# Performance work log

Hardware: AMD Instinct MI355X
Metric: run time of the kernel (lower is better)

## Reference

```python
"""Hybrid streaming-encoder residual block (1 layer), parallel head groups.

Inputs:  x (BATCH, SEQ, D_MODEL) float32 plus per-layer parameters (leading DEPTH axis).
Output:  (BATCH, SEQ, D_MODEL) float32.

Layer l:
  h   = RMSNorm_pre(x)
  [B | C | u | v] = h @ W_in            (one combined input projection)
  conv group : y_a = B * conv3_causal(C * u)       8 heads x 128 ch
  pool group : y_b = per-group Linear(mean_{trailing w}(v) - v), w in {2,4,8,16}
  per-head RMSNorm of each group, per-channel scale on pool group
  x = x + RMSNorm_post( concat(y_a, y_b) @ W_out )
  x = x + RMSNorm_post2( SwiGLU( RMSNorm_pre2(x) ) )
All mixing is causal in time (hence chunk-causal for CHUNK = 64).
"""
import jax, jax.numpy as jnp
from jax import lax

D_MODEL = 2048
BATCH = 2
SEQ = 8192
DEPTH = 1

D_MIX = D_MODEL
CONV_WIDTH = D_MIX // 2
CONV_HEADS = 8
CONV_HEAD_DIM = CONV_WIDTH // CONV_HEADS
CONV_K = 3
POOL_WIDTH = D_MIX - CONV_WIDTH
POOL_WINDOWS = (2, 4, 8, 16)
N_POOL_GROUPS = len(POOL_WINDOWS)
POOL_GROUP_DIM = POOL_WIDTH // N_POOL_GROUPS
IN_PROJ_WIDTH = 3 * CONV_WIDTH + POOL_WIDTH
D_FF = ((8 * D_MODEL // 3 + 255) // 256) * 256
EPS = 1e-6


def rms_norm(x, g):
    xf = x.astype(jnp.float32)
    y = xf * lax.rsqrt(jnp.mean(xf * xf, axis=-1, keepdims=True) + EPS)
    return (y * g.astype(jnp.float32)).astype(x.dtype)


def rms_norm_plain(x):
    xf = x.astype(jnp.float32)
    y = xf * lax.rsqrt(jnp.mean(xf * xf, axis=-1, keepdims=True) + EPS)
    return y.astype(x.dtype)


def short_conv_causal(u, w):
    """Depthwise causal conv over positions. u (B,S,C), w (CONV_K, C)."""
    c = u.shape[-1]
    rhs = w[:, None, :].astype(u.dtype)
    return lax.conv_general_dilated(
        u, rhs, window_strides=(1,), padding=[(CONV_K - 1, 0)],
        dimension_numbers=("NWC", "WIO", "NWC"), feature_group_count=c)


def multiscale_pool_causal(v):
    """Trailing-window mean minus the token itself, one window per channel group.
    v (B,S,POOL_WIDTH) -> (B,S,N_POOL_GROUPS,POOL_GROUP_DIM) float32."""
    bn, s, _ = v.shape
    vg = v.reshape(bn, s, N_POOL_GROUPS, POOL_GROUP_DIM).astype(jnp.float32)
    cs = jnp.cumsum(vg, axis=1)
    pos = jnp.arange(1, s + 1, dtype=jnp.float32)
    outs = []
    for gi, w in enumerate(POOL_WINDOWS):
        c = cs[:, :, gi]
        prev = jnp.pad(c, ((0, 0), (w, 0), (0, 0)))[:, :s]
        cnt = jnp.minimum(pos, float(w))[None, :, None]
        outs.append((c - prev) / cnt - vg[:, :, gi])
    return jnp.stack(outs, axis=2)


def setup_inputs(seed: int = 0) -> dict:
    key = jax.random.key(seed)
    ks = jax.random.split(key, 16)
    L = DEPTH

    def nrm(k, shape, fan_in):
        return jax.random.normal(k, shape, jnp.float32) * (fan_in ** -0.5)

    def gain(k, shape):
        return 1.0 + 0.05 * jax.random.normal(k, shape, jnp.float32)

    return {
        "x": jax.random.normal(ks[0], (BATCH, SEQ, D_MODEL), jnp.float32),
        "ln_mix_pre": gain(ks[1], (L, D_MODEL)),
        "w_in": nrm(ks[2], (L, D_MODEL, IN_PROJ_WIDTH), D_MODEL),
        "conv_w": nrm(ks[3], (L, CONV_K, CONV_WIDTH), CONV_K),
        "pool_w": nrm(ks[4], (L, N_POOL_GROUPS, POOL_GROUP_DIM, POOL_GROUP_DIM), POOL_GROUP_DIM),
        "pool_scale": gain(ks[5], (L, POOL_WIDTH)),
        "w_out": nrm(ks[6], (L, D_MIX, D_MODEL), D_MIX),
        "ln_mix_post": gain(ks[7], (L, D_MODEL)),
        "ln_ffn_pre": gain(ks[8], (L, D_MODEL)),
        "w_gate": nrm(ks[9], (L, D_MODEL, D_FF), D_MODEL),
        "w_up": nrm(ks[10], (L, D_MODEL, D_FF), D_MODEL),
        "w_down": nrm(ks[11], (L, D_FF, D_MODEL), D_FF),
        "ln_ffn_post": gain(ks[12], (L, D_MODEL)),
    }


def reference(x, ln_mix_pre, w_in, conv_w, pool_w, pool_scale, w_out, ln_mix_post,
              ln_ffn_pre, w_gate, w_up, w_down, ln_ffn_post):
    bn, s, _ = x.shape
    for l in range(DEPTH):
        h = rms_norm(x, ln_mix_pre[l])
        proj = jnp.einsum("bsd,de->bse", h, w_in[l])
        gate_b, gate_c, u, v = jnp.split(
            proj, [CONV_WIDTH, 2 * CONV_WIDTH, 3 * CONV_WIDTH], axis=-1)

        y_conv = gate_b * short_conv_causal(gate_c * u, conv_w[l])
        y_conv = rms_norm_plain(y_conv.reshape(bn, s, CONV_HEADS, CONV_HEAD_DIM))
        y_conv = y_conv.reshape(bn, s, CONV_WIDTH)

        pooled = multiscale_pool_causal(v).astype(v.dtype)
        y_pool = jnp.einsum("bsgc,gcd->bsgd", pooled, pool_w[l])
        y_pool = rms_norm_plain(y_pool).reshape(bn, s, POOL_WIDTH) * pool_scale[l]

        mixed = jnp.concatenate([y_conv, y_pool], axis=-1)
        mix_out = jnp.einsum("bse,ed->bsd", mixed, w_out[l])
        x = x + rms_norm(mix_out, ln_mix_post[l])

        hf = rms_norm(x, ln_ffn_pre[l])
        g = jnp.einsum("bsd,df->bsf", hf, w_gate[l])
        up = jnp.einsum("bsd,df->bsf", hf, w_up[l])
        ff = jnp.einsum("bsf,fd->bsd", jax.nn.silu(g) * up, w_down[l])
        x = x + rms_norm(ff, ln_ffn_post[l])
    return x
```

## Files before the change

kernel.hip:

```cpp
#include <hip/hip_runtime.h>
#include <cstdio>
#include <cstdint>
namespace pg8 {
#define PG8_LAS __attribute__((address_space(3)))
typedef unsigned short bf16_t;
typedef short bf16x8 __attribute__((ext_vector_type(8)));
typedef float f32x4 __attribute__((ext_vector_type(4)));
typedef unsigned u32x4 __attribute__((ext_vector_type(4)));
constexpr int BM = 256, BK = 64, HALF = 128, HTB = HALF * BK * 2  , STAGE_BYTES = 8 * HTB, NXCD = 8, WGM = 8;

__host__ __device__ __forceinline__ int lds_byte(int r, int c) { const int st = (r >> 4) * 2 + (c >> 5), rr = r & 15, cc = c & 31, ob = rr * 64 + cc * 2; return st * 1024 + (ob ^ (((ob >> 9) & 1) << 5)); }
__host__ __device__ __forceinline__ void stage_rc(int b, int& R, int& C) { const int st = b / 1024, sb = b % 1024, swz = sb ^ (((sb >> 9) & 1) << 5); R = (st >> 1) * 16 + swz / 64; C = (st & 1) * 32 + (swz % 64) / 2; }
__host__ __device__ __forceinline__ int perm32(int rho) { const int n = rho >> 4, i = rho & 15; return 8 * (i >> 2) + 4 * n + (i & 3); }

struct Unit { int pm, pn; };
struct Gemm { const bf16_t* A; const bf16_t* Bt; int M, N, K; int bdiv; };
__device__ __forceinline__ int btile(const Gemm& g, const Unit& u) { return u.pn + (g.bdiv ? (u.pm / g.bdiv) * (g.N / BM) : 0); }

struct StaticOrder {
    int nM, nN, nwg, G, c;
    __host__ __device__ void init(int M, int N, int G_, int c_) { nM = M / BM; nN = N / BM; nwg = nM * nN; G = G_; c = c_; }
    __host__ __device__ bool next(int i, Unit& u) const {
        const long L = (long)i * G + c; if (L >= nwg) return false;
        int wgid = (int)L; { const int q = nwg / NXCD, r = nwg % NXCD, xcd = wgid % NXCD, off = wgid / NXCD; wgid = (xcd < r ? xcd * (q + 1) : r * (q + 1) + (xcd - r) * q) + off; }
        const int nig = WGM * nN, gid = wgid / nig, fm = gid * WGM, gsz = (nM - fm) < WGM ? (nM - fm) : WGM;
        u.pm = fm + ((wgid % nig) % gsz); u.pn = (wgid % nig) / gsz; return true;
    }
    __device__ __forceinline__ void a_ready(const Unit&) const {}
    __device__ __forceinline__ void done(const Unit&) const {}
};

__device__ __forceinline__ unsigned cvt_pk_bf16(float lo, float hi) { unsigned r; asm volatile("v_cvt_pk_bf16_f32 %0, %1, %2" : "=v"(r) : "v"(lo), "v"(hi)); return r; }

struct EpiBf16 {
    static constexpr bool PERM = true, AFTER_DRAIN = false;
    bf16_t* O; int ldc;
    __device__ __forceinline__ void operator()(const f32x4 (&acc)[2][2][4][2], const Unit& u, int wr, int wc, int fr, int fq) const {
        const int row0 = u.pm * BM + wr * 64 + fr; const int col0 = u.pn * BM + wc * 32 + 8 * fq;
#pragma unroll
        for (int ai = 0; ai < 2; ++ai)
#pragma unroll
            for (int m = 0; m < 4; ++m) { bf16_t* rowp = O + (size_t)(row0 + ai * HALF + m * 16) * ldc + col0;
#pragma unroll
                for (int bj = 0; bj < 2; ++bj) { const f32x4 v0 = acc[ai][bj][m][0], v1 = acc[ai][bj][m][1];
                    u32x4 w; w.x = cvt_pk_bf16(v0[0], v0[1]); w.y = cvt_pk_bf16(v0[2], v0[3]); w.z = cvt_pk_bf16(v1[0], v1[1]); w.w = cvt_pk_bf16(v1[2], v1[3]);
                    *(u32x4*)(rowp + bj * HALF) = w; } }
    }
};

__device__ __forceinline__ float silu_mul(float g, float u) { const float e = __builtin_amdgcn_exp2f(g * -1.4426950408889634f); return g * __builtin_amdgcn_rcpf(1.0f + e) * u; }
struct EpiSwiGLU {
    static constexpr bool PERM = true, AFTER_DRAIN = false;
    bf16_t* O; int ldc;
    __device__ __forceinline__ void operator()(const f32x4 (&acc)[2][2][4][2], const Unit& u, int wr, int wc, int fr, int fq) const {
        const int row0 = u.pm * BM + wr * 64 + fr; const int col0 = u.pn * HALF + wc * 32 + 8 * fq;
#pragma unroll
        for (int ai = 0; ai < 2; ++ai)
#pragma unroll
            for (int m = 0; m < 4; ++m) { bf16_t* rowp = O + (size_t)(row0 + ai * HALF + m * 16) * ldc + col0;
                const f32x4 g0 = acc[ai][0][m][0], g1 = acc[ai][0][m][1], u0 = acc[ai][1][m][0], u1 = acc[ai][1][m][1];
                u32x4 w; w.x = cvt_pk_bf16(silu_mul(g0[0], u0[0]), silu_mul(g0[1], u0[1])); w.y = cvt_pk_bf16(silu_mul(g0[2], u0[2]), silu_mul(g0[3], u0[3]));
                w.z = cvt_pk_bf16(silu_mul(g1[0], u1[0]), silu_mul(g1[1], u1[1])); w.w = cvt_pk_bf16(silu_mul(g1[2], u1[2]), silu_mul(g1[3], u1[3]));
                *(u32x4*)rowp = w; }
    }
};

struct EpiF32Stat {
    static constexpr bool PERM = false, AFTER_DRAIN = false;
    float* O; int ldc; float* part;
    __device__ __forceinline__ void operator()(const f32x4 (&acc)[2][2][4][2], const Unit& u, int wr, int wc, int fr, int fq) const {
        const int col0 = u.pn * BM + wc * 32 + 4 * fq;
#pragma unroll
        for (int ai = 0; ai < 2; ++ai)
#pragma unroll
            for (int m = 0; m < 4; ++m) { const int r = u.pm * BM + ai * HALF + wr * 64 + m * 16 + fr; float* rowp = O + (size_t)r * ldc + col0; float s = 0.f;
#pragma unroll
                for (int bj = 0; bj < 2; ++bj)
#pragma unroll
                    for (int n = 0; n < 2; ++n) { const f32x4 v = acc[ai][bj][m][n]; *(f32x4*)(rowp + bj * HALF + n * 16) = v; s += (v[0] * v[0] + v[1] * v[1]) + (v[2] * v[2] + v[3] * v[3]); }
                s += __shfl_xor(s, 16); s += __shfl_xor(s, 32);
                if (fq == 0) part[(size_t)r * 32 + u.pn * 4 + wc] = s; }
    }
};

struct EpiPool {
    static constexpr bool PERM = true, AFTER_DRAIN = false;
    bf16_t* O; int ldc; const float* scale; PG8_LAS float* scr; float eps;
    __device__ __forceinline__ void operator()(const f32x4 (&acc)[2][2][4][2], const Unit& u, int wr, int wc, int fr, int fq) const {
        const int grp = u.pm >> 6, rb = u.pm & 63;
#pragma unroll
        for (int ai = 0; ai < 2; ++ai)
#pragma unroll
            for (int m = 0; m < 4; ++m) { float s = 0.f;
#pragma unroll
                for (int bj = 0; bj < 2; ++bj)
#pragma unroll
                    for (int n = 0; n < 2; ++n) { const f32x4 v = acc[ai][bj][m][n]; s += (v[0] * v[0] + v[1] * v[1]) + (v[2] * v[2] + v[3] * v[3]); }
                s += __shfl_xor(s, 16); s += __shfl_xor(s, 32);
                if (fq == 0) scr[(ai * HALF + wr * 64 + m * 16 + fr) * 4 + wc] = s;
                asm volatile("" ::: "memory"); }
        asm volatile("s_waitcnt lgkmcnt(0)" ::: "memory"); __builtin_amdgcn_s_barrier(); asm volatile("" ::: "memory");
        const int gc0 = grp * BM + wc * 32 + 8 * fq;
#pragma unroll
        for (int ai = 0; ai < 2; ++ai)
#pragma unroll
            for (int m = 0; m < 4; ++m) { const int rl = ai * HALF + wr * 64 + m * 16 + fr; const f32x4 p = *(const PG8_LAS f32x4*)(scr + rl * 4);
                const float rstd = __builtin_amdgcn_rsqf(((p[0] + p[1]) + (p[2] + p[3])) * (1.0f / 256.0f) + eps);
                bf16_t* rowp = O + (size_t)(rb * BM + rl) * ldc + 1024 + gc0;
#pragma unroll
                for (int bj = 0; bj < 2; ++bj) { const f32x4 s0 = *(const f32x4*)(scale + gc0 + bj * HALF), s1 = *(const f32x4*)(scale + gc0 + bj * HALF + 4);
                    const f32x4 v0 = acc[ai][bj][m][0] * rstd * s0, v1 = acc[ai][bj][m][1] * rstd * s1;
                    u32x4 w; w.x = cvt_pk_bf16(v0[0], v0[1]); w.y = cvt_pk_bf16(v0[2], v0[3]); w.z = cvt_pk_bf16(v1[0], v1[1]); w.w = cvt_pk_bf16(v1[2], v1[3]);
                    *(u32x4*)(rowp + bj * HALF) = w; }
                asm volatile("" ::: "memory"); }
        asm volatile("s_waitcnt lgkmcnt(0)" ::: "memory"); __builtin_amdgcn_s_barrier(); asm volatile("" ::: "memory");
    }
};

template <class Epi, class Sched, bool ALIGN_EPI = false, bool SP2 = false>
__device__ __forceinline__ void gemm_phase(PG8_LAS unsigned char* lds, const Gemm g, const Sched& S, const Epi& E) {
    const int tid = threadIdx.x, wid = __builtin_amdgcn_readfirstlane(tid >> 6), lane = tid & 63, wr = wid >> 2, wc = wid & 3, fr = lane & 15, fq = lane >> 4;
    const int K = g.K, nt = K / BK;
    unsigned voffA[2], voffB[2];
#pragma unroll
    for (int i = 0; i < 2; ++i) { int R, C; stage_rc(tid * 16 + i * 8192, R, C); const int Rb = Epi::PERM ? ((R & ~31) + perm32(R & 31)) : R;
        voffA[i] = (unsigned)(R * K + C) * 2u; voffB[i] = (unsigned)(Rb * K + C) * 2u; }
    const size_t kstep = (size_t)(BK * 2);
    const size_t hstep = (size_t)HALF * K * 2;
    const size_t tstep = 2 * hstep;
    const unsigned ldsw = (unsigned)wid * 1024u;
    const int aoff = lds_byte(wr * 64 + fr, fq * 8), boff = lds_byte(wc * 32 + fr, fq * 8);
#define PG8_SA(b, h) (((b) * 2 + (h)) * HTB)
#define PG8_SB(b, h) ((4 + (b) * 2 + (h)) * HTB)
#define PG8_STAGE(bufoff, gbase, voff) do { _Pragma("unroll") for (int _i = 0; _i < 2; ++_i) \
        __builtin_amdgcn_global_load_lds((const unsigned*)((const char*)(gbase) + (voff)[_i]), (PG8_LAS unsigned*)(lds + (bufoff) + ldsw + _i * 8192), 16, 0, 0); } while (0)
#define PG8_LDA(dst, b, h) do { _Pragma("unroll") for (int m = 0; m < 4; ++m) _Pragma("unroll") for (int k = 0; k < 2; ++k) dst[m][k] = *(const PG8_LAS bf16x8*)(lds + PG8_SA(b, h) + aoff + m * 2048 + k * 1024); } while (0)
#define PG8_LDB(dst, b, h) do { _Pragma("unroll") for (int n = 0; n < 2; ++n) _Pragma("unroll") for (int k = 0; k < 2; ++k) dst[n][k] = *(const PG8_LAS bf16x8*)(lds + PG8_SB(b, h) + boff + n * 2048 + k * 1024); } while (0)
#define PG8_MMA(ai, bj, At, Bt) do { __builtin_amdgcn_s_setprio(1); _Pragma("unroll") for (int m = 0; m < 4; ++m) _Pragma("unroll") for (int n = 0; n < 2; ++n) _Pragma("unroll") for (int k = 0; k < 2; ++k) \
        acc[ai][bj][m][n] = __builtin_amdgcn_mfma_f32_16x16x32_bf16(Bt[n][k], At[m][k], acc[ai][bj][m][n], 0, 0, 0); __builtin_amdgcn_s_setprio(0); } while (0)
#define PG8_WAIT_V(n) asm volatile("s_waitcnt vmcnt(" #n ")" ::: "memory")
#define PG8_WAIT_L(n) asm volatile("s_waitcnt lgkmcnt(" #n ")" ::: "memory")
#define PG8_BAR __builtin_amdgcn_s_barrier()
#define PG8_SCHED __builtin_amdgcn_sched_barrier(0)
    Unit cur, nxt; int ui = 0;
    if (!S.next(0, cur)) return;
    f32x4 acc[2][2][4][2];
#pragma unroll
    for (int a = 0; a < 2; ++a)
#pragma unroll
        for (int b = 0; b < 2; ++b)
#pragma unroll
            for (int m = 0; m < 4; ++m)
#pragma unroll
                for (int n = 0; n < 2; ++n) acc[a][b][m][n] = (f32x4){0.f, 0.f, 0.f, 0.f};
    bf16x8 At[4][2], B0[2][2], B1[2][2];
    const char* cA = (const char*)g.A + (size_t)cur.pm * tstep; const char* cB = (const char*)g.Bt + (size_t)btile(g, cur) * tstep;
    S.a_ready(cur);
    if constexpr (SP2) {
        PG8_STAGE(PG8_SB(0, 0), cB, voffB); PG8_STAGE(PG8_SB(0, 1), cB + hstep, voffB); PG8_STAGE(PG8_SA(0, 0), cA, voffA); PG8_STAGE(PG8_SA(0, 1), cA + hstep, voffA);
        if (wr == 1) PG8_BAR;
        PG8_WAIT_V(2); PG8_BAR;
        PG8_STAGE(PG8_SB(1, 0), cB + kstep, voffB); PG8_STAGE(PG8_SA(1, 0), cA + kstep, voffA); PG8_STAGE(PG8_SB(1, 1), cB + hstep + kstep, voffB);
        PG8_WAIT_V(6); PG8_BAR;
    } else {
        PG8_STAGE(PG8_SB(0, 0), cB, voffB); PG8_STAGE(PG8_SA(0, 0), cA, voffA); PG8_STAGE(PG8_SB(0, 1), cB + hstep, voffB); PG8_STAGE(PG8_SA(0, 1), cA + hstep, voffA);
        if (wr == 1) PG8_BAR;
        PG8_WAIT_V(4); PG8_BAR;
        PG8_STAGE(PG8_SB(1, 0), cB + kstep, voffB); PG8_STAGE(PG8_SA(1, 0), cA + kstep, voffA); PG8_STAGE(PG8_SB(1, 1), cB + hstep + kstep, voffB);
        PG8_WAIT_V(6); PG8_BAR;
    }
    for (;;) {
        const bool has_next = S.next(ui + 1, nxt);
        const char* nA = has_next ? (const char*)g.A + (size_t)nxt.pm * tstep : cA; const char* nB = has_next ? (const char*)g.Bt + (size_t)btile(g, nxt) * tstep : cB;
        for (int t = 0; t < nt; t += 2) {
            const bool last = (t == nt - 2);
            const char* a1 = cA + (size_t)(t + 1) * kstep;
            const char* a2 = last ? nA : cA + (size_t)(t + 2) * kstep; const char* b2 = last ? nB : cB + (size_t)(t + 2) * kstep;
            const char* a3 = a2 + kstep; const char* b3 = b2 + kstep;
            if (last && has_next) S.a_ready(nxt);
            if constexpr (SP2) {
            PG8_LDB(B0, 0, 0); PG8_LDB(B1, 0, 1); PG8_SCHED; PG8_LDA(At, 0, 0); PG8_STAGE(PG8_SA(1, 1), a1 + hstep, voffA);
            PG8_WAIT_V(8); PG8_WAIT_L(0); PG8_BAR; PG8_MMA(0, 0, At, B0); PG8_MMA(0, 1, At, B1); PG8_BAR; PG8_SCHED;
            PG8_LDA(At, 0, 1); PG8_STAGE(PG8_SB(0, 0), b2, voffB); PG8_STAGE(PG8_SB(0, 1), b2 + hstep, voffB); PG8_STAGE(PG8_SA(0, 0), a2, voffA);
            PG8_WAIT_V(8); PG8_WAIT_L(0); PG8_BAR; PG8_MMA(1, 0, At, B0); PG8_MMA(1, 1, At, B1); PG8_BAR; PG8_SCHED;
            PG8_LDB(B0, 1, 0); PG8_LDB(B1, 1, 1); PG8_SCHED; PG8_LDA(At, 1, 0); PG8_STAGE(PG8_SA(0, 1), a2 + hstep, voffA);
            PG8_WAIT_V(8); PG8_WAIT_L(0); PG8_BAR; PG8_MMA(0, 0, At, B0); PG8_MMA(0, 1, At, B1); PG8_BAR; PG8_SCHED;
            PG8_LDA(At, 1, 1); PG8_STAGE(PG8_SB(1, 0), b3, voffB); PG8_STAGE(PG8_SB(1, 1), b3 + hstep, voffB); PG8_STAGE(PG8_SA(1, 0), a3, voffA);
            PG8_WAIT_V(8); PG8_WAIT_L(0); PG8_BAR; PG8_MMA(1, 0, At, B0); PG8_MMA(1, 1, At, B1); PG8_BAR; PG8_SCHED;
            } else {
            PG8_LDB(B0, 0, 0); PG8_SCHED; PG8_LDA(At, 0, 0); PG8_STAGE(PG8_SA(1, 1), a1 + hstep, voffA);
            PG8_WAIT_L(8); PG8_BAR; PG8_WAIT_L(0); PG8_MMA(0, 0, At, B0); PG8_BAR; PG8_SCHED;
            PG8_LDB(B1, 0, 1); PG8_STAGE(PG8_SB(0, 0), b2, voffB);
            PG8_BAR; PG8_WAIT_L(0); PG8_MMA(0, 1, At, B1); PG8_BAR;
            PG8_LDA(At, 0, 1); PG8_STAGE(PG8_SA(0, 0), a2, voffA);
            PG8_BAR; PG8_WAIT_L(0); PG8_MMA(1, 0, At, B0); PG8_BAR; PG8_SCHED;
            PG8_STAGE(PG8_SB(0, 1), b2 + hstep, voffB);
            PG8_WAIT_V(6); PG8_BAR; PG8_MMA(1, 1, At, B1); PG8_BAR;
            PG8_LDB(B0, 1, 0); PG8_SCHED; PG8_LDA(At, 1, 0); PG8_STAGE(PG8_SA(0, 1), a2 + hstep, voffA);
            PG8_WAIT_L(8); PG8_BAR; PG8_WAIT_L(0); PG8_MMA(0, 0, At, B0); PG8_BAR; PG8_SCHED;
            PG8_LDB(B1, 1, 1); PG8_STAGE(PG8_SB(1, 0), b3, voffB);
            PG8_BAR; PG8_WAIT_L(0); PG8_MMA(0, 1, At, B1); PG8_BAR;
            PG8_LDA(At, 1, 1); PG8_STAGE(PG8_SA(1, 0), a3, voffA);
            PG8_BAR; PG8_WAIT_L(0); PG8_MMA(1, 0, At, B0); PG8_BAR; PG8_SCHED;
            PG8_STAGE(PG8_SB(1, 1), b3 + hstep, voffB);
            PG8_WAIT_V(6); PG8_BAR; PG8_MMA(1, 1, At, B1); PG8_BAR;
            }
        }
        if constexpr (ALIGN_EPI) { if (wr == 0) PG8_BAR; }
        if constexpr (!Epi::AFTER_DRAIN) { E(acc, cur, wr, wc, fr, fq); S.done(cur); }
        if (!has_next) break;
#pragma unroll
        for (int a = 0; a < 2; ++a)
#pragma unroll
            for (int b = 0; b < 2; ++b)
#pragma unroll
                for (int m = 0; m < 4; ++m)
#pragma unroll
                    for (int n = 0; n < 2; ++n) acc[a][b][m][n] = (f32x4){0.f, 0.f, 0.f, 0.f};
        cur = nxt; cA = nA; cB = nB; ++ui;
        if constexpr (ALIGN_EPI) { if (wr == 1) PG8_BAR; }
    }
    PG8_WAIT_V(0);
    if constexpr (!ALIGN_EPI) { if (wr == 0) PG8_BAR; }
    PG8_BAR;
    if constexpr (Epi::AFTER_DRAIN) { E.fused(acc, cur, wr, wc, fr, fq, lds, wid, lane); S.done(cur); }
#undef PG8_SA
#undef PG8_SB
#undef PG8_STAGE
#undef PG8_LDA
#undef PG8_LDB
#undef PG8_MMA
#undef PG8_WAIT_V
#undef PG8_WAIT_L
#undef PG8_BAR
#undef PG8_SCHED
}
}

#ifndef MK_MULTI
#define MK_MULTI 0
#endif
#ifndef REPEAT_MASK
#define REPEAT_MASK 0
#endif
#ifndef EXTRA_SYNCS
#define EXTRA_SYNCS 0
#endif
constexpr int NWAVES = 8;
constexpr int BATCH = 2, SEQ = 8192, D = 2048, CW = 1024, PW = 1024, NPROJ = 4096, FF = 5632;
constexpr int M = BATCH * SEQ;
constexpr float EPS = 1e-6f;
constexpr int NPHASE = 9;

constexpr size_t MiB = 1u << 20;
constexpr size_t WS_CTL = 0, CTL_ZERO_BYTES = 16384;
constexpr size_t WS_PART1 = 1 * MiB, WS_PART2 = 3 * MiB;
constexpr size_t WS_WD = 5 * MiB;
constexpr size_t WS_WIN = 27 * MiB;
constexpr size_t WS_WOUT = 43 * MiB;
constexpr size_t WS_WGU = 51 * MiB;
constexpr size_t WS_WPOOL = 95 * MiB;
constexpr size_t WS_H = 96 * MiB;
constexpr size_t WS_FF = 27 * MiB;
constexpr size_t WS_PROJ = 160 * MiB;
constexpr size_t WS_POOLED = 288 * MiB;
constexpr size_t WS_MIXED = 320 * MiB;
constexpr size_t WS_MIXOUT = 160 * MiB;
constexpr size_t WS_ACT = 160 * MiB;
constexpr size_t WS_END = 384 * MiB;
static_assert(WS_FF + (size_t)M * D * 4 <= WS_PROJ && WS_ACT + (size_t)M * FF * 2 <= WS_END && WS_WD + (size_t)D * FF * 2 <= WS_FF, "d_ws map");

constexpr int RING_BYTES = 131072, EPI_SCR_OFF = RING_BYTES, MISC_OFF = RING_BYTES + 4096, LDS_BYTES = 147456;

#define GAS __attribute__((address_space(1)))
#define LAS __attribute__((address_space(3)))
typedef unsigned short bf16;
typedef unsigned v4u __attribute__((ext_vector_type(4)));
typedef unsigned v2u __attribute__((ext_vector_type(2)));
typedef float f32x4 __attribute__((ext_vector_type(4)));
#define LDS_WAIT() asm volatile("s_waitcnt lgkmcnt(0)" ::: "memory")
__device__ __forceinline__ unsigned f2bf(float f) { unsigned u = __builtin_bit_cast(unsigned, f); return (u + 0x7fffu + ((u >> 16) & 1u)) >> 16; }
__device__ __forceinline__ unsigned pk2(float lo, float hi) { return f2bf(lo) | (f2bf(hi) << 16); }
__device__ __forceinline__ float bflo(unsigned w) { return __builtin_bit_cast(float, w << 16); }
__device__ __forceinline__ float bfhi(unsigned w) { return __builtin_bit_cast(float, w & 0xffff0000u); }
__device__ __forceinline__ float wave_sum(float v) {
#pragma unroll
    for (int o = 1; o < 64; o <<= 1) v += __shfl_xor(v, o);
    return v;
}

typedef GAS unsigned gu32;
#define RLX_AGENT __ATOMIC_RELAXED, __HIP_MEMORY_SCOPE_AGENT
#define XB_TMO      128
#define XB_XCNT(j)  (256  + 64 * (j))
#define XB_XSUB(j)  (1280 + 64 * (j))
#define XB_XGEN(j)  (2304 + 64 * (j))
#define XB_TOP      3328
#define XB_TOPGEN   3392
#define XCD_BAR_WORDS 3456
#define XB_SPIN_CAP (1u << 18)

__device__ __forceinline__ unsigned xb_ld(unsigned* p)              { return __hip_atomic_load(p, __ATOMIC_RELAXED, __HIP_MEMORY_SCOPE_AGENT); }
__device__ __forceinline__ unsigned xb_add(unsigned* p, unsigned v) { return __hip_atomic_fetch_add(p, v, __ATOMIC_RELAXED, __HIP_MEMORY_SCOPE_AGENT); }
__device__ __forceinline__ unsigned xb_xcc_id() { return (unsigned)__builtin_amdgcn_s_getreg((3 << 11) | 20) & 0xFu; }
#define XB_SPIN(cond, bar) do { unsigned _sp = 0; while (cond) { __builtin_amdgcn_s_sleep(1); \
    if ((++_sp & 255u) == 0u) { if (xb_ld(&(bar)[XB_TMO])) break; if (_sp > XB_SPIN_CAP) { atomicAdd(&(bar)[XB_TMO], 1u); break; } } } } while (0)

struct XcdBarrier {
    unsigned* bar; unsigned x;
    volatile LAS unsigned* st;
};

__device__ __forceinline__ XcdBarrier xcd_barrier_post(unsigned* bar, volatile LAS unsigned* st) {
    XcdBarrier b; b.bar = bar; b.x = xb_xcc_id(); b.st = st;
    if (threadIdx.x == 0) (void)xb_add(&bar[XB_XCNT(b.x)], 1u);
    return b;
}
__device__ __forceinline__ void xcd_barrier_complete(unsigned* bar, unsigned x, unsigned& nloc, unsigned& nx) {
    const unsigned G = gridDim.x * gridDim.y * gridDim.z;
    unsigned sum, cnt, mine, sp = 0u;
    for (;;) {
        sum = 0u; cnt = 0u; mine = 0u;
#pragma unroll
        for (unsigned j = 0; j < 16; ++j) { const unsigned c = xb_ld(&bar[XB_XCNT(j)]); sum += c; cnt += (c > 0u) ? 1u : 0u; mine = (j == x) ? c : mine; }
        if (sum == G) break;
        __builtin_amdgcn_s_sleep(1);
        if ((++sp & 255u) == 0u) { if (xb_ld(&bar[XB_TMO])) break; if (sp > XB_SPIN_CAP) { atomicAdd(&bar[XB_TMO], 1u); break; } }
    }
    nloc = mine > 0u ? mine : 1u; nx = cnt > 0u ? cnt : 1u;
}

__device__ __forceinline__ void xcd_barrier(const XcdBarrier& b) {
    asm volatile("s_waitcnt vmcnt(0)" ::: "memory");
    __syncthreads();
    if (threadIdx.x == 0) {
        unsigned* bar = b.bar;
        __builtin_amdgcn_s_waitcnt(0);
        unsigned nloc = b.st[0], nx = b.st[1];
        if (nloc == 0u) { xcd_barrier_complete(bar, b.x, nloc, nx); b.st[0] = nloc; b.st[1] = nx; }
        const unsigned old = xb_add(&bar[XB_XSUB(b.x)], 1u);
        const unsigned gen = old / nloc;
        if (old + 1u == (gen + 1u) * nloc) {
            __builtin_amdgcn_fence(__ATOMIC_RELEASE, "agent");
            asm volatile("s_waitcnt vmcnt(0)" ::: "memory");
            const unsigned og = xb_add(&bar[XB_TOP], 1u);
            const unsigned tg = og / nx;
            if (og + 1u == (tg + 1u) * nx) xb_add(&bar[XB_TOPGEN], 1u);
            else XB_SPIN(xb_ld(&bar[XB_TOPGEN]) == tg, bar);
            __builtin_amdgcn_fence(__ATOMIC_ACQUIRE, "agent");
            xb_add(&bar[XB_XGEN(b.x)], 1u);
            asm volatile("s_waitcnt vmcnt(0)" ::: "memory");
        } else {
            XB_SPIN(xb_ld(&bar[XB_XGEN(b.x)]) == gen, bar);
            __builtin_amdgcn_fence(__ATOMIC_ACQUIRE, "agent");
            asm volatile("s_waitcnt vmcnt(0)" ::: "memory");
        }
    }
    __syncthreads();
}

struct Frame {
    LAS unsigned char* lds;
    int tid, lane, wave, vcu, G;
    const float *x, *g_pre, *w_in, *conv_w, *pool_w, *pool_scale, *w_out, *g_post, *g_fpre, *w_gate, *w_up, *w_down, *g_fpost;
    float* out; unsigned char* ws;
};

template <int MODE>
__device__ __forceinline__ void p0_transpose_item(const float* W, int K, int N, bf16* WT, LAS float* scr, int item, int lane) {
    const int nblk = N / 32, kb = item / nblk, nb = item % nblk, k0 = 64 * kb, n0 = 32 * nb;
    const int drow0 = MODE == 0 ? n0 : ((n0 >> 7) * 256 + (n0 & 127) + (MODE == 2 ? 128 : 0));
#pragma unroll 8
    for (int i = 0; i < 32; ++i) { const int kk = 2 * i + (lane >> 5); scr[kk * 33 + (lane & 31)] = W[(size_t)(k0 + kk) * N + n0 + (lane & 31)]; }
    LDS_WAIT(); asm volatile("" ::: "memory");
    const int c = lane & 7;
#pragma unroll
    for (int j = 0; j < 4; ++j) { const int n = (lane >> 3) + 8 * j; const LAS float* s = scr + (8 * c) * 33 + n;
        v4u o; o.x = pk2(s[0 * 33], s[1 * 33]); o.y = pk2(s[2 * 33], s[3 * 33]); o.z = pk2(s[4 * 33], s[5 * 33]); o.w = pk2(s[6 * 33], s[7 * 33]);
        *(GAS v4u*)(WT + (size_t)(drow0 + n) * K + k0 + 8 * c) = o; }
    LDS_WAIT(); asm volatile("" ::: "memory");
}

__device__ __forceinline__ void p0_prologue(Frame& F) {
    LAS float* scr = (LAS float*)(F.lds + F.wave * 16384);
    const int gw = F.vcu * NWAVES + F.wave, NGW = F.G * NWAVES;
    unsigned char* ws = F.ws;
    constexpr int I_IN = (D / 64) * (NPROJ / 32), I_OUT = (D / 64) * (D / 32), I_G = (D / 64) * (FF / 32), I_D = (FF / 64) * (D / 32), I_P1 = (256 / 64) * (256 / 32), I_P = 4 * I_P1;
    constexpr int NITEMS = I_IN + I_OUT + 2 * I_G + I_D + I_P;
    for (int it = gw; it < NITEMS; it += NGW) {
        int r = it;
        if (r < I_IN) { p0_transpose_item<0>(F.w_in, D, NPROJ, (bf16*)(ws + WS_WIN), scr, r, F.lane); continue; } r -= I_IN;
        if (r < I_OUT) { p0_transpose_item<0>(F.w_out, D, D, (bf16*)(ws + WS_WOUT), scr, r, F.lane); continue; } r -= I_OUT;
        if (r < I_G) { p0_transpose_item<1>(F.w_gate, D, FF, (bf16*)(ws + WS_WGU), scr, r, F.lane); continue; } r -= I_G;
        if (r < I_G) { p0_transpose_item<2>(F.w_up, D, FF, (bf16*)(ws + WS_WGU), scr, r, F.lane); continue; } r -= I_G;
        if (r < I_D) { p0_transpose_item<0>(F.w_down, FF, D, (bf16*)(ws + WS_WD), scr, r, F.lane); continue; } r -= I_D;
        { const int g = r / I_P1; p0_transpose_item<0>(F.pool_w + (size_t)g * 65536, 256, 256, (bf16*)(ws + WS_WPOOL) + (size_t)g * 65536, scr, r % I_P1, F.lane); }
    }
    f32x4 gv[8];
#pragma unroll
    for (int j = 0; j < 8; ++j) gv[j] = ((const GAS f32x4*)F.g_pre)[F.lane + 64 * j];
    bf16* H = (bf16*)(ws + WS_H);
    for (int m = gw; m < M; m += NGW) {
        const GAS f32x4* xr = (const GAS f32x4*)(F.x + (size_t)m * D) + F.lane;
        f32x4 v[8]; float s = 0.f;
#pragma unroll
        for (int j = 0; j < 8; ++j) { v[j] = xr[64 * j]; s += (v[j].x * v[j].x + v[j].y * v[j].y) + (v[j].z * v[j].z + v[j].w * v[j].w); }
        const float rstd = 1.0f / sqrtf(wave_sum(s) * (1.0f / D) + EPS);
        GAS v2u* o8 = (GAS v2u*)(H + (size_t)m * D) + F.lane;
#pragma unroll
        for (int j = 0; j < 8; ++j) { const f32x4 y = v[j] * rstd * gv[j]; v2u w; w.x = pk2(y.x, y.y); w.y = pk2(y.z, y.w); o8[64 * j] = w; }
    }
}

__device__ __forceinline__ void unpack16(const bf16* p, float (&f)[16]) {
    const v4u a = *(const GAS v4u*)p, b = *((const GAS v4u*)p + 1);
    f[0] = bflo(a.x); f[1] = bfhi(a.x); f[2] = bflo(a.y); f[3] = bfhi(a.y); f[4] = bflo(a.z); f[5] = bfhi(a.z); f[6] = bflo(a.w); f[7] = bfhi(a.w);
    f[8] = bflo(b.x); f[9] = bfhi(b.x); f[10] = bflo(b.y); f[11] = bfhi(b.y); f[12] = bflo(b.z); f[13] = bfhi(b.z); f[14] = bflo(b.w); f[15] = bfhi(b.w);
}
__device__ __forceinline__ void pack16_store(bf16* p, const float (&f)[16]) {
    v4u a, b; a.x = pk2(f[0], f[1]); a.y = pk2(f[2], f[3]); a.z = pk2(f[4], f[5]); a.w = pk2(f[6], f[7]);
    b.x = pk2(f[8], f[9]); b.y = pk2(f[10], f[11]); b.z = pk2(f[12], f[13]); b.w = pk2(f[14], f[15]);
    *(GAS v4u*)p = a; *((GAS v4u*)p + 1) = b;
}
__device__ __forceinline__ void p2_mixer(Frame& F) {
    const int gw = F.vcu * NWAVES + F.wave, NGW = F.G * NWAVES, l = F.lane;
    const bf16* P = (const bf16*)(F.ws + WS_PROJ);
    bf16* MIX = (bf16*)(F.ws + WS_MIXED); bf16* PO = (bf16*)(F.ws + WS_POOLED);
    float w0[16], w1[16], w2[16];
#pragma unroll
    for (int i = 0; i < 16; ++i) { w0[i] = F.conv_w[0 * CW + 16 * l + i]; w1[i] = F.conv_w[1 * CW + 16 * l + i]; w2[i] = F.conv_w[2 * CW + 16 * l + i]; }
    const int wlen = 2 << (l >> 4);
    for (int chunk = gw; chunk < M / 8; chunk += NGW) {
        const int m0 = chunk * 8, t0 = m0 % SEQ;
        {
            float cu1[16], cu2[16];
#pragma unroll
            for (int i = 0; i < 16; ++i) { cu1[i] = 0.f; cu2[i] = 0.f; }
            if (t0 > 0) {
                float c[16], u[16];
                unpack16(P + (size_t)(m0 - 1) * NPROJ + CW + 16 * l, c); unpack16(P + (size_t)(m0 - 1) * NPROJ + 2 * CW + 16 * l, u);
#pragma unroll
                for (int i = 0; i < 16; ++i) cu1[i] = c[i] * u[i];
                unpack16(P + (size_t)(m0 - 2) * NPROJ + CW + 16 * l, c); unpack16(P + (size_t)(m0 - 2) * NPROJ + 2 * CW + 16 * l, u);
#pragma unroll
                for (int i = 0; i < 16; ++i) cu2[i] = c[i] * u[i];
            }
#pragma unroll 1
            for (int r = 0; r < 8; ++r) {
                const bf16* row = P + (size_t)(m0 + r) * NPROJ + 16 * l;
                float b[16], c[16], u[16], y[16];
                unpack16(row, b); unpack16(row + CW, c); unpack16(row + 2 * CW, u);
                float ss = 0.f;
#pragma unroll
                for (int i = 0; i < 16; ++i) { const float cu0 = c[i] * u[i]; y[i] = b[i] * (w0[i] * cu2[i] + w1[i] * cu1[i] + w2[i] * cu0); ss += y[i] * y[i]; cu2[i] = cu1[i]; cu1[i] = cu0; }
                ss += __shfl_xor(ss, 1); ss += __shfl_xor(ss, 2); ss += __shfl_xor(ss, 4);
                const float rstd = 1.0f / sqrtf(ss * (1.0f / 128.0f) + EPS);
#pragma unroll
                for (int i = 0; i < 16; ++i) y[i] *= rstd;
                pack16_store(MIX + (size_t)(m0 + r) * D + 16 * l, y);
            }
        }
        {
            const bf16* vcol = P + 3 * CW + 16 * l;
            float S[16];
#pragma unroll
            for (int i = 0; i < 16; ++i) S[i] = 0.f;
#pragma unroll 1
            for (int j = 1; j < 16; ++j) if (j < wlen && t0 - j >= 0) { float v[16]; unpack16(vcol + (size_t)(m0 - j) * NPROJ, v);
#pragma unroll
                for (int i = 0; i < 16; ++i) S[i] += v[i]; }
            bf16* orow = PO + ((size_t)(l >> 4) * M + m0) * 256 + 16 * (l & 15);
#pragma unroll 1
            for (int r = 0; r < 8; ++r) {
                const int t = t0 + r; float v[16], o[16]; unpack16(vcol + (size_t)(m0 + r) * NPROJ, v);
                const int cnt = (t + 1) < wlen ? (t + 1) : wlen; const float inv = 1.0f / (float)cnt;
#pragma unroll
                for (int i = 0; i < 16; ++i) { S[i] += v[i]; o[i] = S[i] * inv - v[i]; }
                pack16_store(orow + (size_t)r * 256, o);
                if (t - wlen + 1 >= 0) { float q[16]; unpack16(vcol + (size_t)(m0 + r - wlen + 1) * NPROJ, q);
#pragma unroll
                    for (int i = 0; i < 16; ++i) S[i] -= q[i]; }
            }
        }
    }
}

__device__ __forceinline__ void p5_resnorm(Frame& F) {
    const int gw = F.vcu * NWAVES + F.wave, NGW = F.G * NWAVES, l = F.lane;
    const float* MO = (const float*)(F.ws + WS_MIXOUT); const float* part = (const float*)(F.ws + WS_PART1); bf16* H = (bf16*)(F.ws + WS_H);
    f32x4 g1[8], g2[8];
#pragma unroll
    for (int j = 0; j < 8; ++j) { g1[j] = ((const GAS f32x4*)F.g_post)[l + 64 * j]; g2[j] = ((const GAS f32x4*)F.g_fpre)[l + 64 * j]; }
    for (int m = gw; m < M; m += NGW) {
        const float p = l < 32 ? part[(size_t)m * 32 + l] : 0.f;
        const float rstd1 = 1.0f / sqrtf(wave_sum(p) * (1.0f / D) + EPS);
        const GAS f32x4* xr = (const GAS f32x4*)(F.x + (size_t)m * D) + l; const GAS f32x4* mr = (const GAS f32x4*)(MO + (size_t)m * D) + l;
        GAS f32x4* orow = (GAS f32x4*)(F.out + (size_t)m * D) + l;
        f32x4 v[8]; float s = 0.f;
#pragma unroll
        for (int j = 0; j < 8; ++j) { v[j] = xr[64 * j] + mr[64 * j] * rstd1 * g1[j]; orow[64 * j] = v[j]; s += (v[j].x * v[j].x + v[j].y * v[j].y) + (v[j].z * v[j].z + v[j].w * v[j].w); }
        const float rstd2 = 1.0f / sqrtf(wave_sum(s) * (1.0f / D) + EPS);
        GAS v2u* o8 = (GAS v2u*)(H + (size_t)m * D) + l;
#pragma unroll
        for (int j = 0; j < 8; ++j) { const f32x4 y = v[j] * rstd2 * g2[j]; v2u w; w.x = pk2(y.x, y.y); w.y = pk2(y.z, y.w); o8[64 * j] = w; }
    }
}
__device__ __forceinline__ void p8_final(Frame& F) {
    const int gw = F.vcu * NWAVES + F.wave, NGW = F.G * NWAVES, l = F.lane;
    const float* FFO = (const float*)(F.ws + WS_FF); const float* part = (const float*)(F.ws + WS_PART2);
    f32x4 g3[8];
#pragma unroll
    for (int j = 0; j < 8; ++j) g3[j] = ((const GAS f32x4*)F.g_fpost)[l + 64 * j];
    for (int m = gw; m < M; m += NGW) {
        const float p = l < 32 ? part[(size_t)m * 32 + l] : 0.f;
        const float rstd = 1.0f / sqrtf(wave_sum(p) * (1.0f / D) + EPS);
        const GAS f32x4* fr = (const GAS f32x4*)(FFO + (size_t)m * D) + l; GAS f32x4* orow = (GAS f32x4*)(F.out + (size_t)m * D) + l;
#pragma unroll
        for (int j = 0; j < 8; ++j) orow[64 * j] = orow[64 * j] + fr[64 * j] * rstd * g3[j];
    }
}

struct Args { const float* in[13]; float* out; unsigned char* ws; int ph_lo, ph_hi; };
__global__ void __launch_bounds__(NWAVES * 64, 2) mk_fwd(Args args) {
    extern __shared__ __attribute__((aligned(16))) unsigned char lds[];
    Frame F;
    F.lds = (LAS unsigned char*)lds;
    F.tid = threadIdx.x; F.lane = F.tid & 63; F.wave = __builtin_amdgcn_readfirstlane(F.tid >> 6);
    F.G = gridDim.x; { const int bx = blockIdx.x; F.vcu = (F.G % 8 == 0) ? (bx % 8) * (F.G / 8) + bx / 8 : bx; }
    F.x = args.in[0]; F.g_pre = args.in[1]; F.w_in = args.in[2]; F.conv_w = args.in[3]; F.pool_w = args.in[4]; F.pool_scale = args.in[5]; F.w_out = args.in[6];
    F.g_post = args.in[7]; F.g_fpre = args.in[8]; F.w_gate = args.in[9]; F.w_up = args.in[10]; F.w_down = args.in[11]; F.g_fpost = args.in[12];
    F.out = args.out; F.ws = args.ws;
    unsigned char* ws = args.ws;
    const int lo = args.ph_lo, hi = args.ph_hi;
#ifdef ONLY_PHASE
#define IN(k) ((k) == ONLY_PHASE && lo <= (k) && (k) < hi)
#else
#define IN(k) (lo <= (k) && (k) < hi)
#endif
#if MK_MULTI
#define SEAM(k) do { } while (0)
#else
    volatile LAS unsigned* MISC = (volatile LAS unsigned*)(F.lds + MISC_OFF);
    if (F.tid < 64) MISC[F.tid] = 0u;
    __syncthreads();
    const XcdBarrier bar = xcd_barrier_post((unsigned*)(ws + WS_CTL), MISC + 8);
#define GRID_SYNC() xcd_barrier(bar)
#define SEAM(k) do { if (IN(k) && IN((k) + 1)) GRID_SYNC(); } while (0)
#endif
#if MK_MULTI
#define REP(k) for (int rep_ = 0; rep_ < 1; ++rep_)
#else
#define REP(k) for (int rep_ = 0; rep_ < 1 + ((REPEAT_MASK >> (k)) & 1); ++rep_, (rep_ < 1 + ((REPEAT_MASK >> (k)) & 1) ? GRID_SYNC() : (void)0))
#endif
    typedef pg8::bf16_t bt;
    if (IN(0)) REP(0) p0_prologue(F);
#if !MK_MULTI
    for (int e_ = 0; e_ < EXTRA_SYNCS; ++e_) GRID_SYNC();
#endif
    SEAM(0);
    if (IN(1)) REP(1) {
        pg8::Gemm g{(const bt*)(ws + WS_H), (const bt*)(ws + WS_WIN), M, NPROJ, D, 0}; pg8::StaticOrder S; S.init(M, NPROJ, F.G, (int)blockIdx.x);
        pg8::EpiBf16 E{(bt*)(ws + WS_PROJ), NPROJ};
        pg8::gemm_phase<pg8::EpiBf16, pg8::StaticOrder, true, true>(F.lds, g, S, E);
    }
    SEAM(1);
    if (IN(2)) REP(2) p2_mixer(F);
    SEAM(2);
    if (IN(3)) REP(3) {
        int kpool = 256; asm volatile("" : "+s"(kpool));
        pg8::Gemm g{(const bt*)(ws + WS_POOLED), (const bt*)(ws + WS_WPOOL), 4 * M, 256, kpool, 64}; pg8::StaticOrder S; S.init(4 * M, 256, F.G, (int)blockIdx.x);
        pg8::EpiPool E{(bt*)(ws + WS_MIXED), D, F.pool_scale, (LAS float*)(F.lds + EPI_SCR_OFF), EPS};
        pg8::gemm_phase<pg8::EpiPool, pg8::StaticOrder, true, true>(F.lds, g, S, E);
    }
    SEAM(3);
    if (IN(4)) REP(4) {
        pg8::Gemm g{(const bt*)(ws + WS_MIXED), (const bt*)(ws + WS_WOUT), M, D, D, 0}; pg8::StaticOrder S; S.init(M, D, F.G, (int)blockIdx.x);
        pg8::EpiF32Stat E{(float*)(ws + WS_MIXOUT), D, (float*)(ws + WS_PART1)};
        pg8::gemm_phase<pg8::EpiF32Stat, pg8::StaticOrder, true, true>(F.lds, g, S, E);
    }
    SEAM(4);
    if (IN(5)) REP(5) p5_resnorm(F);
    SEAM(5);
    if (IN(6)) REP(6) {
        pg8::Gemm g{(const bt*)(ws + WS_H), (const bt*)(ws + WS_WGU), M, 2 * FF, D, 0}; pg8::StaticOrder S; S.init(M, 2 * FF, F.G, (int)blockIdx.x);
        pg8::EpiSwiGLU E{(bt*)(ws + WS_ACT), FF};
        pg8::gemm_phase<pg8::EpiSwiGLU, pg8::StaticOrder, true, true>(F.lds, g, S, E);
    }
    SEAM(6);
    if (IN(7)) REP(7) {
        pg8::Gemm g{(const bt*)(ws + WS_ACT), (const bt*)(ws + WS_WD), M, D, FF, 0}; pg8::StaticOrder S; S.init(M, D, F.G, (int)blockIdx.x);
        pg8::EpiF32Stat E{(float*)(ws + WS_FF), D, (float*)(ws + WS_PART2)};
        pg8::gemm_phase<pg8::EpiF32Stat, pg8::StaticOrder, true, true>(F.lds, g, S, E);
    }
    SEAM(7);
    if (IN(8)) p8_final(F);
#undef IN
#undef SEAM
#undef REP
}

extern "C" void kernel_launch(void* const* d_in, const int* in_sizes, int n_in, void* d_out, int out_size, void* d_ws, size_t ws_size, hipStream_t stream) {
    static int grid = 0;
    if (grid == 0) {
        if (n_in != 13 || in_sizes[0] != M * D || out_size != M * D || ws_size < WS_END) { fprintf(stderr, "kernel_launch: shape/workspace mismatch (n_in %d, in0 %d, out %d, ws %zu, need %zu); nothing launched\n", n_in, n_in > 0 ? in_sizes[0] : -1, out_size, ws_size, (size_t)WS_END); grid = -1; return; }
        int dev = 0, cus = 0, per_cu = 0;
        if (hipGetDevice(&dev) != hipSuccess || hipDeviceGetAttribute(&cus, hipDeviceAttributeMultiprocessorCount, dev) != hipSuccess) { fprintf(stderr, "kernel_launch: device query failed\n"); grid = -1; return; }
        if (hipFuncSetAttribute((const void*)mk_fwd, hipFuncAttributeMaxDynamicSharedMemorySize, LDS_BYTES) != hipSuccess) { fprintf(stderr, "kernel_launch: hipFuncSetAttribute failed\n"); grid = -1; return; }
        if (hipOccupancyMaxActiveBlocksPerMultiprocessor(&per_cu, (const void*)mk_fwd, NWAVES * 64, LDS_BYTES) != hipSuccess || per_cu < 1) { fprintf(stderr, "kernel_launch: occupancy query says %d blocks per CU\n", per_cu); per_cu = 1; }
        (void)hipGetLastError();
        grid = cus;
    }
    if (grid < 0) return;
    Args a{};
    for (int i = 0; i < 13; ++i) a.in[i] = (const float*)d_in[i];
    a.out = (float*)d_out; a.ws = (unsigned char*)d_ws;
#if MK_MULTI
    for (int p = 0; p < NPHASE; ++p) { a.ph_lo = p; a.ph_hi = p + 1; hipLaunchKernelGGL(mk_fwd, dim3(grid), dim3(NWAVES * 64), LDS_BYTES, stream, a); }
#else
    a.ph_lo = 0; a.ph_hi = NPHASE;
    if (hipMemsetAsync((char*)d_ws + WS_CTL, 0, CTL_ZERO_BYTES, stream) != hipSuccess) { fprintf(stderr, "kernel_launch: hipMemsetAsync failed\n"); return; }
    hipLaunchKernelGGL(mk_fwd, dim3(grid), dim3(NWAVES * 64), LDS_BYTES, stream, a);
    const hipError_t e = hipPeekAtLastError();
    if (e != hipSuccess) fprintf(stderr, "kernel_launch: launch failed: %s (grid %d)\n", hipGetErrorString(e), grid);
#endif
}
```

Baseline: 1.436 ms.

## Store GEMM outputs as bf16 and recompute residual in final phase

The out-projection and down-projection GEMM epilogues now write bf16 instead of fp32, keeping the fp32 sum-of-squares partials for the row norms. The residual-norm phase no longer writes the intermediate x to the output. The final phase rebuilds x + norm(mix_out) + norm(ff) from the original x and both bf16 buffers, which removes an fp32 write and read-modify-write of the output. This cuts HBM traffic in the epilogues and elementwise phases, at the cost of bf16 rounding on the pre-norm GEMM outputs and a larger workspace (WS_END grows).

After: 1.404 ms. 2.3% less time.

```diff
diff --git a/kernel.hip b/kernel.hip
--- a/kernel.hip
+++ b/kernel.hip
@@ -65,19 +65,20 @@
     }
 };
 
-struct EpiF32Stat {
-    static constexpr bool PERM = false, AFTER_DRAIN = false;
-    float* O; int ldc; float* part;
+struct EpiBf16Stat {
+    static constexpr bool PERM = true, AFTER_DRAIN = false;
+    bf16_t* O; int ldc; float* part;
     __device__ __forceinline__ void operator()(const f32x4 (&acc)[2][2][4][2], const Unit& u, int wr, int wc, int fr, int fq) const {
-        const int col0 = u.pn * BM + wc * 32 + 4 * fq;
+        const int col0 = u.pn * BM + wc * 32 + 8 * fq;
 #pragma unroll
         for (int ai = 0; ai < 2; ++ai)
 #pragma unroll
-            for (int m = 0; m < 4; ++m) { const int r = u.pm * BM + ai * HALF + wr * 64 + m * 16 + fr; float* rowp = O + (size_t)r * ldc + col0; float s = 0.f;
-#pragma unroll
-                for (int bj = 0; bj < 2; ++bj)
-#pragma unroll
-                    for (int n = 0; n < 2; ++n) { const f32x4 v = acc[ai][bj][m][n]; *(f32x4*)(rowp + bj * HALF + n * 16) = v; s += (v[0] * v[0] + v[1] * v[1]) + (v[2] * v[2] + v[3] * v[3]); }
+            for (int m = 0; m < 4; ++m) { const int r = u.pm * BM + ai * HALF + wr * 64 + m * 16 + fr; bf16_t* rowp = O + (size_t)r * ldc + col0; float s = 0.f;
+#pragma unroll
+                for (int bj = 0; bj < 2; ++bj) { const f32x4 v0 = acc[ai][bj][m][0], v1 = acc[ai][bj][m][1];
+                    s += ((v0[0] * v0[0] + v0[1] * v0[1]) + (v0[2] * v0[2] + v0[3] * v0[3])) + ((v1[0] * v1[0] + v1[1] * v1[1]) + (v1[2] * v1[2] + v1[3] * v1[3]));
+                    u32x4 w; w.x = cvt_pk_bf16(v0[0], v0[1]); w.y = cvt_pk_bf16(v0[2], v0[3]); w.z = cvt_pk_bf16(v1[0], v1[1]); w.w = cvt_pk_bf16(v1[2], v1[3]);
+                    *(u32x4*)(rowp + bj * HALF) = w; }
                 s += __shfl_xor(s, 16); s += __shfl_xor(s, 32);
                 if (fq == 0) part[(size_t)r * 32 + u.pn * 4 + wc] = s; }
     }
@@ -265,10 +266,10 @@
 constexpr size_t WS_PROJ = 160 * MiB;
 constexpr size_t WS_POOLED = 288 * MiB;
 constexpr size_t WS_MIXED = 320 * MiB;
-constexpr size_t WS_MIXOUT = 160 * MiB;
+constexpr size_t WS_MIXOUT = 384 * MiB;
 constexpr size_t WS_ACT = 160 * MiB;
-constexpr size_t WS_END = 384 * MiB;
-static_assert(WS_FF + (size_t)M * D * 4 <= WS_PROJ && WS_ACT + (size_t)M * FF * 2 <= WS_END && WS_WD + (size_t)D * FF * 2 <= WS_FF, "d_ws map");
+constexpr size_t WS_END = 448 * MiB;
+static_assert(WS_FF + (size_t)M * D * 2 <= WS_WPOOL && WS_ACT + (size_t)M * FF * 2 <= WS_MIXOUT && WS_MIXOUT + (size_t)M * D * 2 <= WS_END && WS_WD + (size_t)D * FF * 2 <= WS_FF, "d_ws map");
 
 constexpr int RING_BYTES = 131072, EPI_SCR_OFF = RING_BYTES, MISC_OFF = RING_BYTES + 4096, LDS_BYTES = 147456;
 
@@ -485,41 +486,49 @@
     }
 }
 
+__device__ __forceinline__ void ld8(const float* p, f32x4& a, f32x4& b) { a = *(const GAS f32x4*)p; b = *((const GAS f32x4*)p + 1); }
+__device__ __forceinline__ void bf8(const bf16* p, f32x4& a, f32x4& b) { const v4u w = *(const GAS v4u*)p; a = (f32x4){bflo(w.x), bfhi(w.x), bflo(w.y), bfhi(w.y)}; b = (f32x4){bflo(w.z), bfhi(w.z), bflo(w.w), bfhi(w.w)}; }
+__device__ __forceinline__ float sq4(const f32x4 v) { return (v.x * v.x + v.y * v.y) + (v.z * v.z + v.w * v.w); }
 __device__ __forceinline__ void p5_resnorm(Frame& F) {
     const int gw = F.vcu * NWAVES + F.wave, NGW = F.G * NWAVES, l = F.lane;
-    const float* MO = (const float*)(F.ws + WS_MIXOUT); const float* part = (const float*)(F.ws + WS_PART1); bf16* H = (bf16*)(F.ws + WS_H);
-    f32x4 g1[8], g2[8];
-#pragma unroll
-    for (int j = 0; j < 8; ++j) { g1[j] = ((const GAS f32x4*)F.g_post)[l + 64 * j]; g2[j] = ((const GAS f32x4*)F.g_fpre)[l + 64 * j]; }
+    const bf16* MO = (const bf16*)(F.ws + WS_MIXOUT); const float* part = (const float*)(F.ws + WS_PART1); bf16* H = (bf16*)(F.ws + WS_H);
+    f32x4 g1[4][2], g2[4][2];
+#pragma unroll
+    for (int j = 0; j < 4; ++j) { ld8(F.g_post + 8 * l + 512 * j, g1[j][0], g1[j][1]); ld8(F.g_fpre + 8 * l + 512 * j, g2[j][0], g2[j][1]); }
     for (int m = gw; m < M; m += NGW) {
         const float p = l < 32 ? part[(size_t)m * 32 + l] : 0.f;
         const float rstd1 = 1.0f / sqrtf(wave_sum(p) * (1.0f / D) + EPS);
-        const GAS f32x4* xr = (const GAS f32x4*)(F.x + (size_t)m * D) + l; const GAS f32x4* mr = (const GAS f32x4*)(MO + (size_t)m * D) + l;
-        GAS f32x4* orow = (GAS f32x4*)(F.out + (size_t)m * D) + l;
-        f32x4 v[8]; float s = 0.f;
-#pragma unroll
-        for (int j = 0; j < 8; ++j) { v[j] = xr[64 * j] + mr[64 * j] * rstd1 * g1[j]; orow[64 * j] = v[j]; s += (v[j].x * v[j].x + v[j].y * v[j].y) + (v[j].z * v[j].z + v[j].w * v[j].w); }
+        const float* xr = F.x + (size_t)m * D + 8 * l; const bf16* mr = MO + (size_t)m * D + 8 * l;
+        f32x4 v[4][2]; float s = 0.f;
+#pragma unroll
+        for (int j = 0; j < 4; ++j) { f32x4 x0, x1, m0, m1; ld8(xr + 512 * j, x0, x1); bf8(mr + 512 * j, m0, m1);
+            v[j][0] = x0 + m0 * rstd1 * g1[j][0]; v[j][1] = x1 + m1 * rstd1 * g1[j][1]; s += sq4(v[j][0]) + sq4(v[j][1]); }
         const float rstd2 = 1.0f / sqrtf(wave_sum(s) * (1.0f / D) + EPS);
-        GAS v2u* o8 = (GAS v2u*)(H + (size_t)m * D) + l;
-#pragma unroll
-        for (int j = 0; j < 8; ++j) { const f32x4 y = v[j] * rstd2 * g2[j]; v2u w; w.x = pk2(y.x, y.y); w.y = pk2(y.z, y.w); o8[64 * j] = w; }
+        bf16* hr = H + (size_t)m * D + 8 * l;
+#pragma unroll
+        for (int j = 0; j < 4; ++j) { const f32x4 y0 = v[j][0] * rstd2 * g2[j][0], y1 = v[j][1] * rstd2 * g2[j][1];
+            v4u w; w.x = pk2(y0.x, y0.y); w.y = pk2(y0.z, y0.w); w.z = pk2(y1.x, y1.y); w.w = pk2(y1.z, y1.w); *(GAS v4u*)(hr + 512 * j) = w; }
     }
 }
 __device__ __forceinline__ void p8_final(Frame& F) {
     const int gw = F.vcu * NWAVES + F.wave, NGW = F.G * NWAVES, l = F.lane;
-    const float* FFO = (const float*)(F.ws + WS_FF); const float* part = (const float*)(F.ws + WS_PART2);
-    f32x4 g3[8];
-#pragma unroll
-    for (int j = 0; j < 8; ++j) g3[j] = ((const GAS f32x4*)F.g_fpost)[l + 64 * j];
+    const bf16* MO = (const bf16*)(F.ws + WS_MIXOUT); const bf16* FFO = (const bf16*)(F.ws + WS_FF);
+    const float* part1 = (const float*)(F.ws + WS_PART1); const float* part2 = (const float*)(F.ws + WS_PART2);
+    f32x4 g1[4][2], g3[4][2];
+#pragma unroll
+    for (int j = 0; j < 4; ++j) { ld8(F.g_post + 8 * l + 512 * j, g1[j][0], g1[j][1]); ld8(F.g_fpost + 8 * l + 512 * j, g3[j][0], g3[j][1]); }
     for (int m = gw; m < M; m += NGW) {
-        const float p = l < 32 ? part[(size_t)m * 32 + l] : 0.f;
-        const float rstd = 1.0f / sqrtf(wave_sum(p) * (1.0f / D) + EPS);
-        const GAS f32x4* fr = (const GAS f32x4*)(FFO + (size_t)m * D) + l; GAS f32x4* orow = (GAS f32x4*)(F.out + (size_t)m * D) + l;
-#pragma unroll
-        for (int j = 0; j < 8; ++j) orow[64 * j] = orow[64 * j] + fr[64 * j] * rstd * g3[j];
-    }
-}
-
+        const float p1 = l < 32 ? part1[(size_t)m * 32 + l] : 0.f, p2 = l < 32 ? part2[(size_t)m * 32 + l] : 0.f;
+        const float rstd1 = 1.0f / sqrtf(wave_sum(p1) * (1.0f / D) + EPS), rstd2 = 1.0f / sqrtf(wave_sum(p2) * (1.0f / D) + EPS);
+        const float* xr = F.x + (size_t)m * D + 8 * l; const bf16* mr = MO + (size_t)m * D + 8 * l; const bf16* fr = FFO + (size_t)m * D + 8 * l;
+        float* orow = F.out + (size_t)m * D + 8 * l;
+#pragma unroll
+        for (int j = 0; j < 4; ++j) { f32x4 x0, x1, m0, m1, f0, f1; ld8(xr + 512 * j, x0, x1); bf8(mr + 512 * j, m0, m1); bf8(fr + 512 * j, f0, f1);
+            *(GAS f32x4*)(orow + 512 * j) = x0 + m0 * rstd1 * g1[j][0] + f0 * rstd2 * g3[j][0]; *((GAS f32x4*)(orow + 512 * j) + 1) = x1 + m1 * rstd1 * g1[j][1] + f1 * rstd2 * g3[j][1]; }
+    }
+}
+
+__device__ __forceinline__ int opaque_int(int v) { asm volatile("" : "+s"(v)); return v; }
 struct Args { const float* in[13]; float* out; unsigned char* ws; int ph_lo, ph_hi; };
 __global__ void __launch_bounds__(NWAVES * 64, 2) mk_fwd(Args args) {
     extern __shared__ __attribute__((aligned(16))) unsigned char lds[];
@@ -550,7 +559,7 @@
 #if MK_MULTI
 #define REP(k) for (int rep_ = 0; rep_ < 1; ++rep_)
 #else
-#define REP(k) for (int rep_ = 0; rep_ < 1 + ((REPEAT_MASK >> (k)) & 1); ++rep_, (rep_ < 1 + ((REPEAT_MASK >> (k)) & 1) ? GRID_SYNC() : (void)0))
+#define REP(k) for (int rep_ = 0, nrep_ = (((REPEAT_MASK >> (k)) & 1) ? opaque_int(2) : 1); rep_ < nrep_; ++rep_, (rep_ < nrep_ ? GRID_SYNC() : (void)0))
 #endif
     typedef pg8::bf16_t bt;
     if (IN(0)) REP(0) p0_prologue(F);
@@ -575,8 +584,8 @@
     SEAM(3);
     if (IN(4)) REP(4) {
         pg8::Gemm g{(const bt*)(ws + WS_MIXED), (const bt*)(ws + WS_WOUT), M, D, D, 0}; pg8::StaticOrder S; S.init(M, D, F.G, (int)blockIdx.x);
-        pg8::EpiF32Stat E{(float*)(ws + WS_MIXOUT), D, (float*)(ws + WS_PART1)};
-        pg8::gemm_phase<pg8::EpiF32Stat, pg8::StaticOrder, true, true>(F.lds, g, S, E);
+        pg8::EpiBf16Stat E{(bt*)(ws + WS_MIXOUT), D, (float*)(ws + WS_PART1)};
+        pg8::gemm_phase<pg8::EpiBf16Stat, pg8::StaticOrder, true, true>(F.lds, g, S, E);
     }
     SEAM(4);
     if (IN(5)) REP(5) p5_resnorm(F);
@@ -589,8 +598,8 @@
     SEAM(6);
     if (IN(7)) REP(7) {
         pg8::Gemm g{(const bt*)(ws + WS_ACT), (const bt*)(ws + WS_WD), M, D, FF, 0}; pg8::StaticOrder S; S.init(M, D, F.G, (int)blockIdx.x);
-        pg8::EpiF32Stat E{(float*)(ws + WS_FF), D, (float*)(ws + WS_PART2)};
-        pg8::gemm_phase<pg8::EpiF32Stat, pg8::StaticOrder, true, true>(F.lds, g, S, E);
+        pg8::EpiBf16Stat E{(bt*)(ws + WS_FF), D, (float*)(ws + WS_PART2)};
+        pg8::gemm_phase<pg8::EpiBf16Stat, pg8::StaticOrder, true, true>(F.lds, g, S, E);
     }
     SEAM(7);
     if (IN(8)) p8_final(F);
```
